# Kernel optimization log

Hardware: AMD Instinct MI355X
Metric: run time of the kernel (lower is better)

Reference implementation:

```python
"""Hybrid bidirectional encoder block (Griffin-style parallel gated merge).

One trunk layer:
  h = RMSNorm(x)
  [u_a | u_b | gate_logits] = h @ W_in            (single combined input projection)
  branch A: centred width-4 depthwise conv -> bidirectional RG-LRU (forward + backward
            scans with separate gate / decay parameters, summed) -> project to D_MODEL
  branch B: multi-scale centred mean pooling (windows 2,4,8,16 on 4 channel groups,
            cumulative-sum form) minus identity -> per-group linear -> per-channel scale
            -> project to D_MODEL
  merge:    m = sigmoid(g_a) * A + sigmoid(g_b) * B ;  x = x + m @ W_out
  ffn:      x = x + W_down(gelu(gate) * val), [gate | val] = centred conv3(RMSNorm(x) @ W_up)
final RMSNorm.

Input  x: (BATCH, SEQ, D_MODEL) float32.  Per-layer parameters carry a leading DEPTH axis.
Output: (BATCH, SEQ, D_MODEL).
"""
import jax, jax.numpy as jnp
from jax import lax

D_MODEL = 1024
BATCH = 4
SEQ = 8192
DEPTH = 1

LRU_WIDTH = D_MODEL * 5 // 4
LRU_HEADS = 10
LRU_HEAD_DIM = LRU_WIDTH // LRU_HEADS
LRU_C = 8.0
LRU_CONV = 4
POOL_WIDTH = D_MODEL
POOL_WINDOWS = (2, 4, 8, 16)
POOL_GROUPS = len(POOL_WINDOWS)
POOL_GROUP_DIM = POOL_WIDTH // POOL_GROUPS
N_BRANCHES = 2
IN_WIDTH = LRU_WIDTH + POOL_WIDTH + N_BRANCHES * D_MODEL
D_FF = D_MODEL * 11 // 4
FFN_CONV = 3
RMS_EPS = 1e-6


def rms_norm(x, g):
    x32 = x.astype(jnp.float32)
    y = x32 * lax.rsqrt(jnp.mean(x32 * x32, axis=-1, keepdims=True) + RMS_EPS)
    return (y * g.astype(jnp.float32)).astype(x.dtype)


def depthwise_conv(x, w, b, left):
    """Depthwise conv over positions. x (B,S,C), w (K,C), b (C); tap k has offset k-left."""
    k_width = w.shape[0]
    s = x.shape[1]
    xp = jnp.pad(x, ((0, 0), (left, k_width - 1 - left), (0, 0)))
    y = b
    for k in range(k_width):
        y = y + w[k] * xp[:, k:k + s]
    return y


def block_diag(x, w, b):
    """Block-diagonal linear map. x (B,S,H*I), w (H,I,J), b (H*J)."""
    bsz, s, _ = x.shape
    h, i, j = w.shape
    y = jnp.einsum('bshi,hij->bshj', x.reshape(bsz, s, h, i), w)
    return y.reshape(bsz, s, h * j) + b


def _lin_combine(left, right):
    a_l, b_l = left
    a_r, b_r = right
    return a_l * a_r, a_r * b_l + b_r


def rglru_direction(xc, wa, ba, wx, bx, lam, reverse):
    """One direction of the RG-LRU. xc (B,S,LRU_WIDTH) -> h (B,S,LRU_WIDTH) float32."""
    x32 = xc.astype(jnp.float32)
    r = jax.nn.sigmoid(block_diag(xc, wa, ba).astype(jnp.float32))
    i = jax.nn.sigmoid(block_diag(xc, wx, bx).astype(jnp.float32))
    log_a = -LRU_C * r * jax.nn.softplus(-lam.astype(jnp.float32))
    a = jnp.exp(log_a)
    b_in = jnp.sqrt(-jnp.expm1(2.0 * log_a)) * (i * x32)
    _, h = lax.associative_scan(_lin_combine, (a, b_in), axis=1, reverse=reverse)
    return h


def multiscale_pool(u):
    """Centred mean over window w per channel group, minus the token. u (B,S,POOL_WIDTH)."""
    bsz, s, width = u.shape
    u32 = u.astype(jnp.float32)
    csum = jnp.concatenate([jnp.zeros((bsz, 1, width), jnp.float32),
                            jnp.cumsum(u32, axis=1)], axis=1)
    t = jnp.arange(s)
    outs = []
    for g, w in enumerate(POOL_WINDOWS):
        sl = slice(g * POOL_GROUP_DIM, (g + 1) * POOL_GROUP_DIM)
        cg = csum[..., sl]
        lo = jnp.clip(t - w // 2, 0, s - 1)
        hi = jnp.clip(t + w // 2 - 1, 0, s - 1)
        win_sum = jnp.take(cg, hi + 1, axis=1) - jnp.take(cg, lo, axis=1)
        count = (hi - lo + 1).astype(jnp.float32)[None, :, None]
        outs.append(win_sum / count - u32[..., sl])
    return jnp.concatenate(outs, axis=-1).astype(u.dtype)


def setup_inputs(seed: int = 0) -> dict:
    key = jax.random.key(seed)
    ks = jax.random.split(key, 32)
    f32 = jnp.float32
    L = DEPTH

    def nrm(k, shape, scale):
        return jax.random.normal(k, shape, f32) * scale

    def gain(k, shape):
        return 1.0 + 0.05 * jax.random.normal(k, shape, f32)

    def lru_lambda(k):
        u = jax.random.uniform(k, (L, LRU_WIDTH), f32, 0.9, 0.999)
        s = u ** (1.0 / LRU_C)
        return jnp.log(s) - jnp.log1p(-s)

    return {
        "x": jax.random.normal(ks[0], (BATCH, SEQ, D_MODEL), f32),
        "g_mix": gain(ks[1], (L, D_MODEL)),
        "w_in": nrm(ks[2], (L, D_MODEL, IN_WIDTH), D_MODEL ** -0.5),
        "b_gate": nrm(ks[3], (L, N_BRANCHES * D_MODEL), 0.01),
        "conv_a_w": nrm(ks[4], (L, LRU_CONV, LRU_WIDTH), LRU_CONV ** -0.5),
        "conv_a_b": nrm(ks[5], (L, LRU_WIDTH), 0.01),
        "wa_f": nrm(ks[6], (L, LRU_HEADS, LRU_HEAD_DIM, LRU_HEAD_DIM), LRU_HEAD_DIM ** -0.5),
        "ba_f": nrm(ks[7], (L, LRU_WIDTH), 0.01),
        "wx_f": nrm(ks[8], (L, LRU_HEADS, LRU_HEAD_DIM, LRU_HEAD_DIM), LRU_HEAD_DIM ** -0.5),
        "bx_f": nrm(ks[9], (L, LRU_WIDTH), 0.01),
        "lam_f": lru_lambda(ks[10]),
        "wa_b": nrm(ks[11], (L, LRU_HEADS, LRU_HEAD_DIM, LRU_HEAD_DIM), LRU_HEAD_DIM ** -0.5),
        "ba_b": nrm(ks[12], (L, LRU_WIDTH), 0.01),
        "wx_b": nrm(ks[13], (L, LRU_HEADS, LRU_HEAD_DIM, LRU_HEAD_DIM), LRU_HEAD_DIM ** -0.5),
        "bx_b": nrm(ks[14], (L, LRU_WIDTH), 0.01),
        "lam_b": lru_lambda(ks[15]),
        "w_pool": nrm(ks[16], (L, POOL_GROUPS, POOL_GROUP_DIM, POOL_GROUP_DIM), POOL_GROUP_DIM ** -0.5),
        "b_pool": nrm(ks[17], (L, POOL_WIDTH), 0.01),
        "pool_scale": gain(ks[18], (L, POOL_WIDTH)),
        "p_a": nrm(ks[19], (L, LRU_WIDTH, D_MODEL), LRU_WIDTH ** -0.5),
        "p_b": nrm(ks[20], (L, POOL_WIDTH, D_MODEL), POOL_WIDTH ** -0.5),
        "w_out": nrm(ks[21], (L, D_MODEL, D_MODEL), D_MODEL ** -0.5),
        "g_ffn": gain(ks[22], (L, D_MODEL)),
        "w_up": nrm(ks[23], (L, D_MODEL, 2 * D_FF), D_MODEL ** -0.5),
        "conv_f_w": nrm(ks[24], (L, FFN_CONV, 2 * D_FF), FFN_CONV ** -0.5),
        "conv_f_b": nrm(ks[25], (L, 2 * D_FF), 0.01),
        "w_down": nrm(ks[26], (L, D_FF, D_MODEL), D_FF ** -0.5),
        "g_final": gain(ks[27], (D_MODEL,)),
    }


def reference(x, g_mix, w_in, b_gate, conv_a_w, conv_a_b, wa_f, ba_f, wx_f, bx_f, lam_f,
              wa_b, ba_b, wx_b, bx_b, lam_b, w_pool, b_pool, pool_scale, p_a, p_b, w_out,
              g_ffn, w_up, conv_f_w, conv_f_b, w_down, g_final):
    for l in range(DEPTH):
        h = rms_norm(x, g_mix[l])
        proj = h @ w_in[l]
        u_a = proj[..., :LRU_WIDTH]
        u_b = proj[..., LRU_WIDTH:LRU_WIDTH + POOL_WIDTH]
        gate_logits = proj[..., LRU_WIDTH + POOL_WIDTH:] + b_gate[l]

        xa = depthwise_conv(u_a, conv_a_w[l], conv_a_b[l], LRU_CONV // 2)
        h_fwd = rglru_direction(xa, wa_f[l], ba_f[l], wx_f[l], bx_f[l], lam_f[l], False)
        h_bwd = rglru_direction(xa, wa_b[l], ba_b[l], wx_b[l], bx_b[l], lam_b[l], True)
        y_a = (h_fwd + h_bwd).astype(x.dtype) @ p_a[l]

        pooled = multiscale_pool(u_b)
        y_b = (block_diag(pooled, w_pool[l], b_pool[l]) * pool_scale[l]) @ p_b[l]

        gates = jax.nn.sigmoid(gate_logits.astype(jnp.float32)).astype(x.dtype)
        merged = gates[..., :D_MODEL] * y_a + gates[..., D_MODEL:] * y_b
        x = x + merged @ w_out[l]

        h = rms_norm(x, g_ffn[l])
        up = depthwise_conv(h @ w_up[l], conv_f_w[l], conv_f_b[l], FFN_CONV // 2)
        act = jax.nn.gelu(up[..., :D_FF], approximate=True) * up[..., D_FF:]
        x = x + act @ w_down[l]
    return rms_norm(x, g_final)
```

## Files before the change

kernel.hip:

```cpp
#include <hip/hip_runtime.h>
#include <cstdio>
#include <cstdint>

#ifndef MK_N_LAUNCHES
#define MK_N_LAUNCHES 1
#endif
namespace pg8 {
#define PG8_LAS __attribute__((address_space(3)))
typedef unsigned short bf16_t;
typedef short bf16x8 __attribute__((ext_vector_type(8)));
typedef float f32x4 __attribute__((ext_vector_type(4)));
typedef unsigned u32x4 __attribute__((ext_vector_type(4)));
constexpr int BM = 256, BK = 64, HALF = 128, HTB = HALF * BK * 2  , STAGE_BYTES = 8 * HTB, NXCD = 8, WGM = 8;

__host__ __device__ __forceinline__ int lds_byte(int r, int c) { const int st = (r >> 4) * 2 + (c >> 5), rr = r & 15, cc = c & 31, ob = rr * 64 + cc * 2; return st * 1024 + (ob ^ (((ob >> 9) & 1) << 5)); }
__host__ __device__ __forceinline__ void stage_rc(int b, int& R, int& C) { const int st = b / 1024, sb = b % 1024, swz = sb ^ (((sb >> 9) & 1) << 5); R = (st >> 1) * 16 + swz / 64; C = (st & 1) * 32 + (swz % 64) / 2; }
__host__ __device__ __forceinline__ int perm32(int rho) { const int n = rho >> 4, i = rho & 15; return 8 * (i >> 2) + 4 * n + (i & 3); }

struct Unit { int pm, pn; };
struct Gemm { const bf16_t* A; const bf16_t* Bt; int M, N, K; };

struct StaticOrder {
    int nM, nN, nwg, G, c;
    __host__ __device__ void init(int M, int N, int G_, int c_) { nM = M / BM; nN = N / BM; nwg = nM * nN; G = G_; c = c_; }
// ... 2 lines not shown
        int wgid = (int)L; { const int q = nwg / NXCD, r = nwg % NXCD, xcd = wgid % NXCD, off = wgid / NXCD; wgid = (xcd < r ? xcd * (q + 1) : r * (q + 1) + (xcd - r) * q) + off; }
        const int nig = WGM * nN, gid = wgid / nig, fm = gid * WGM, gsz = (nM - fm) < WGM ? (nM - fm) : WGM;
        u.pm = fm + ((wgid % nig) % gsz); u.pn = (wgid % nig) / gsz; return true;
    }
    __device__ __forceinline__ void a_ready(const Unit&) const {}
    __device__ __forceinline__ void done(const Unit&) const {}
};

__device__ __forceinline__ unsigned cvt_pk_bf16(float lo, float hi) { unsigned r; asm volatile("v_cvt_pk_bf16_f32 %0, %1, %2" : "=v"(r) : "v"(lo), "v"(hi)); return r; }
__device__ __forceinline__ float bflo(unsigned w) { return __uint_as_float(w << 16); }
__device__ __forceinline__ float bfhi(unsigned w) { return __uint_as_float(w & 0xffff0000u); }
typedef unsigned u32x2 __attribute__((ext_vector_type(2)));
constexpr float LOG2E = 1.4426950408889634f;

struct EpiG1 {
    static constexpr bool PERM = true, AFTER_DRAIN = false, HAS_MID = false; int tmid;
    bf16_t* UA; bf16_t* UB; bf16_t* RAT; bf16_t* GB; const float* rs1; const float* bgate;
    __device__ __forceinline__ void mid(f32x4 (&)[2][2][4][2], const Unit&, int, int, int, int) const {}
    __device__ __forceinline__ void operator()(const f32x4 (&acc)[2][2][4][2], const Unit& u, int wr, int wc, int fr, int fq) const {
        const int row0_ = u.pm * BM + wr * 64 + fr;
        int row0 = row0_; asm volatile("" : "+v"(row0));
        if (u.pn < 9) {
            bf16_t* base; int ldc, colt;
            if (u.pn < 5) { base = UA; ldc = 1280; colt = u.pn * 256; } else { base = UB; ldc = 1024; colt = (u.pn - 5) * 256; }
            const int col0 = colt + wc * 32 + 8 * fq;
#pragma unroll
            for (int ai = 0; ai < 2; ++ai)
#pragma unroll
                for (int m = 0; m < 4; ++m) { const int row = row0 + ai * HALF + m * 16; const float rs = rs1[row]; bf16_t* rowp = base + (size_t)row * ldc + col0;
#pragma unroll
                    for (int bj = 0; bj < 2; ++bj) { const f32x4 v0 = acc[ai][bj][m][0] * rs, v1 = acc[ai][bj][m][1] * rs;
// ... 11 lines not shown
                    float ra[8], gb[8];
#pragma unroll
                    for (int n = 0; n < 2; ++n)
#pragma unroll
                        for (int j = 0; j < 4; ++j) { const float ea = __builtin_amdgcn_exp2f(acc[ai][0][m][n][j] * rs + ba[n][j]); const float eb = fminf(__builtin_amdgcn_exp2f(acc[ai][1][m][n][j] * rs + bb[n][j]), 1e18f);
                            gb[4 * n + j] = __builtin_amdgcn_rcpf(1.0f + eb); ra[4 * n + j] = (1.0f + eb) * __builtin_amdgcn_rcpf(1.0f + ea); }
                    u32x4 w; w.x = cvt_pk_bf16(ra[0], ra[1]); w.y = cvt_pk_bf16(ra[2], ra[3]); w.z = cvt_pk_bf16(ra[4], ra[5]); w.w = cvt_pk_bf16(ra[6], ra[7]);
                    *(u32x4*)((char*)RAT + ((unsigned)row * 1024u + (unsigned)ch0) * 2u) = w;
                    w.x = cvt_pk_bf16(gb[0], gb[1]); w.y = cvt_pk_bf16(gb[2], gb[3]); w.z = cvt_pk_bf16(gb[4], gb[5]); w.w = cvt_pk_bf16(gb[6], gb[7]);
                    *(u32x4*)((char*)GB + ((unsigned)row * 1024u + (unsigned)ch0) * 2u) = w; }
        }
    }
};

struct EpiMerge {
    static constexpr bool PERM = true, AFTER_DRAIN = false, HAS_MID = true; int tmid;
    const bf16_t* RAT; const bf16_t* GB; const float* bc; bf16_t* MG;
    __device__ __forceinline__ void mid(f32x4 (&acc)[2][2][4][2], const Unit& u, int wr, int wc, int fr, int fq) const {
        const int row0_ = u.pm * BM + wr * 64 + fr, col0 = u.pn * BM + wc * 32 + 8 * fq;
        int row0 = row0_; asm volatile("" : "+v"(row0));
#pragma unroll
        for (int ai = 0; ai < 2; ++ai)
#pragma unroll
            for (int m = 0; m < 4; ++m) { const unsigned rb = ((unsigned)(row0 + ai * HALF + m * 16) * 1024u + (unsigned)col0) * 2u;
#pragma unroll
                for (int bj = 0; bj < 2; ++bj) { const u32x4 w = *(const u32x4*)((const char*)RAT + (rb + bj * HALF * 2u));
                    acc[ai][bj][m][0] *= (f32x4){bflo(w.x), bfhi(w.x), bflo(w.y), bfhi(w.y)}; acc[ai][bj][m][1] *= (f32x4){bflo(w.z), bfhi(w.z), bflo(w.w), bfhi(w.w)}; }
                asm volatile("" ::: "memory"); }
    }
    __device__ __forceinline__ void operator()(const f32x4 (&acc)[2][2][4][2], const Unit& u, int wr, int wc, int fr, int fq) const {
        const int row0_ = u.pm * BM + wr * 64 + fr, col0 = u.pn * BM + wc * 32 + 8 * fq;
// ... 5 lines not shown
            for (int n = 0; n < 2; ++n) bv[bj][n] = *(const f32x4*)(bc + col0 + bj * HALF + 4 * n);
#pragma unroll
        for (int ai = 0; ai < 2; ++ai)
#pragma unroll
            for (int m = 0; m < 4; ++m) { const unsigned rb = ((unsigned)(row0 + ai * HALF + m * 16) * 1024u + (unsigned)col0) * 2u;
#pragma unroll
                for (int bj = 0; bj < 2; ++bj) { const u32x4 g = *(const u32x4*)((const char*)GB + (rb + bj * HALF * 2u));
                    const f32x4 v0 = (acc[ai][bj][m][0] + bv[bj][0]) * (f32x4){bflo(g.x), bfhi(g.x), bflo(g.y), bfhi(g.y)}, v1 = (acc[ai][bj][m][1] + bv[bj][1]) * (f32x4){bflo(g.z), bfhi(g.z), bflo(g.w), bfhi(g.w)};
                    u32x4 w; w.x = cvt_pk_bf16(v0[0], v0[1]); w.y = cvt_pk_bf16(v0[2], v0[3]); w.z = cvt_pk_bf16(v1[0], v1[1]); w.w = cvt_pk_bf16(v1[2], v1[3]);
                    *(u32x4*)((char*)MG + (rb + bj * HALF * 2u)) = w; }
                asm volatile("" ::: "memory"); }
    }
};

template <bool WRITE_BF> struct EpiRes {
    static constexpr bool PERM = false, AFTER_DRAIN = false, HAS_MID = false; int tmid;
    const float* xin; float* out; bf16_t* XB; float* PS;
    __device__ __forceinline__ void mid(f32x4 (&)[2][2][4][2], const Unit&, int, int, int, int) const {}
    __device__ __forceinline__ void operator()(const f32x4 (&acc)[2][2][4][2], const Unit& u, int wr, int wc, int fr, int fq) const {
        const int row0_ = u.pm * BM + wr * 64 + fr, col0 = u.pn * BM + wc * 32 + 4 * fq;
        int row0 = row0_; asm volatile("" : "+v"(row0));
#pragma unroll
        for (int ai = 0; ai < 2; ++ai)
#pragma unroll
            for (int m = 0; m < 4; ++m) { const int row = row0 + ai * HALF + m * 16; const unsigned off = (unsigned)row * 1024u + (unsigned)col0; float ss = 0.f;
#pragma unroll
                for (int bj = 0; bj < 2; ++bj)
#pragma unroll
                    for (int n = 0; n < 2; ++n) { const unsigned o = off + bj * HALF + n * 16; const f32x4 x1 = *(const f32x4*)((const char*)xin + o * 4u) + acc[ai][bj][m][n]; *(f32x4*)((char*)out + o * 4u) = x1;
                        ss += (x1[0] * x1[0] + x1[1] * x1[1]) + (x1[2] * x1[2] + x1[3] * x1[3]);
                        if (WRITE_BF) { u32x2 w; w.x = cvt_pk_bf16(x1[0], x1[1]); w.y = cvt_pk_bf16(x1[2], x1[3]); *(u32x2*)((char*)XB + o * 2u) = w; } }
                ss += __shfl_xor(ss, 16); ss += __shfl_xor(ss, 32);
                if (fq == 0) PS[(size_t)row * 16 + u.pn * 4 + wc] = ss; }
    }
};

struct EpiUp {
    static constexpr bool PERM = true, AFTER_DRAIN = false, HAS_MID = false; int tmid;
    const float* PS; bf16_t* UP; int ldc;
    __device__ __forceinline__ void mid(f32x4 (&)[2][2][4][2], const Unit&, int, int, int, int) const {}
    __device__ __forceinline__ void operator()(const f32x4 (&acc)[2][2][4][2], const Unit& u, int wr, int wc, int fr, int fq) const {
        const int row0_ = u.pm * BM + wr * 64 + fr, col0 = u.pn * BM + wc * 32 + 8 * fq;
        int row0 = row0_; asm volatile("" : "+v"(row0));
#pragma unroll
        for (int ai = 0; ai < 2; ++ai)
#pragma unroll
            for (int m = 0; m < 4; ++m) { const int row = row0 + ai * HALF + m * 16; const f32x4* ps = (const f32x4*)(PS + (size_t)row * 16);
                const f32x4 s4 = (ps[0] + ps[1]) + (ps[2] + ps[3]); const float rs = 1.0f / sqrtf(((s4[0] + s4[1]) + (s4[2] + s4[3])) * (1.0f / 1024.0f) + 1e-6f);
                bf16_t* rowp = UP + (size_t)row * ldc + col0;
#pragma unroll
                for (int bj = 0; bj < 2; ++bj) { const f32x4 v0 = acc[ai][bj][m][0] * rs, v1 = acc[ai][bj][m][1] * rs;
                    u32x4 w; w.x = cvt_pk_bf16(v0[0], v0[1]); w.y = cvt_pk_bf16(v0[2], v0[3]); w.z = cvt_pk_bf16(v1[0], v1[1]); w.w = cvt_pk_bf16(v1[2], v1[3]);
                    *(u32x4*)(rowp + bj * HALF) = w; } }
    }
};
template <class Epi, class Sched, bool ALIGN_EPI = false, bool SP2 = false>
__device__ __forceinline__ void gemm_phase(PG8_LAS unsigned char* lds, const Gemm g, const Sched& S, const Epi& E) {
    const int tid = threadIdx.x, wid = __builtin_amdgcn_readfirstlane(tid >> 6), lane = tid & 63, wr = wid >> 2, wc = wid & 3, fr = lane & 15, fq = lane >> 4;
    const int K = g.K, nt = K / BK;
    unsigned voffA[2], voffB[2];
#pragma unroll
    for (int i = 0; i < 2; ++i) { int R, C; stage_rc(tid * 16 + i * 8192, R, C); const int Rb = Epi::PERM ? ((R & ~31) + perm32(R & 31)) : R;
        voffA[i] = (unsigned)(R * K + C) * 2u; voffB[i] = (unsigned)(Rb * K + C) * 2u; }
    const size_t kstep = (size_t)(BK * 2);
    const size_t hstep = (size_t)HALF * K * 2;
    const size_t tstep = 2 * hstep;
    const unsigned ldsw = (unsigned)wid * 1024u;
    const int aoff = lds_byte(wr * 64 + fr, fq * 8), boff = lds_byte(wc * 32 + fr, fq * 8);
#define PG8_SA(b, h) (((b) * 2 + (h)) * HTB)
#define PG8_SB(b, h) ((4 + (b) * 2 + (h)) * HTB)
#define PG8_STAGE(bufoff, gbase, voff) do { _Pragma("unroll") for (int _i = 0; _i < 2; ++_i) \
        __builtin_amdgcn_global_load_lds((const unsigned*)((const char*)(gbase) + (voff)[_i]), (PG8_LAS unsigned*)(lds + (bufoff) + ldsw + _i * 8192), 16, 0, 0); } while (0)
#define PG8_LDA(dst, b, h) do { _Pragma("unroll") for (int m = 0; m < 4; ++m) _Pragma("unroll") for (int k = 0; k < 2; ++k) dst[m][k] = *(const PG8_LAS bf16x8*)(lds + PG8_SA(b, h) + aoff + m * 2048 + k * 1024); } while (0)
#define PG8_LDB(dst, b, h) do { _Pragma("unroll") for (int n = 0; n < 2; ++n) _Pragma("unroll") for (int k = 0; k < 2; ++k) dst[n][k] = *(const PG8_LAS bf16x8*)(lds + PG8_SB(b, h) + boff + n * 2048 + k * 1024); } while (0)
#define PG8_MMA(ai, bj, At, Bt) do { __builtin_amdgcn_s_setprio(1); _Pragma("unroll") for (int m = 0; m < 4; ++m) _Pragma("unroll") for (int n = 0; n < 2; ++n) _Pragma("unroll") for (int k = 0; k < 2; ++k) \
        acc[ai][bj][m][n] = __builtin_amdgcn_mfma_f32_16x16x32_bf16(Bt[n][k], At[m][k], acc[ai][bj][m][n], 0, 0, 0); __builtin_amdgcn_s_setprio(0); } while (0)
#define PG8_WAIT_V(n) asm volatile("s_waitcnt vmcnt(" #n ")" ::: "memory")
#define PG8_WAIT_L(n) asm volatile("s_waitcnt lgkmcnt(" #n ")" ::: "memory")
#define PG8_BAR __builtin_amdgcn_s_barrier()
#define PG8_SCHED __builtin_amdgcn_sched_barrier(0)
    Unit cur, nxt; int ui = 0;
    if (!S.next(0, cur)) return;
    f32x4 acc[2][2][4][2];
#pragma unroll
    for (int a = 0; a < 2; ++a)
#pragma unroll
        for (int b = 0; b < 2; ++b)
#pragma unroll
            for (int m = 0; m < 4; ++m)
#pragma unroll
                for (int n = 0; n < 2; ++n) acc[a][b][m][n] = (f32x4){0.f, 0.f, 0.f, 0.f};
    bf16x8 At[4][2], B0[2][2], B1[2][2];
    const char* cA = (const char*)g.A + (size_t)cur.pm * tstep; const char* cB = (const char*)g.Bt + (size_t)cur.pn * tstep;
    S.a_ready(cur);
    if constexpr (SP2) {
        PG8_STAGE(PG8_SB(0, 0), cB, voffB); PG8_STAGE(PG8_SB(0, 1), cB + hstep, voffB); PG8_STAGE(PG8_SA(0, 0), cA, voffA); PG8_STAGE(PG8_SA(0, 1), cA + hstep, voffA);
        if (wr == 1) PG8_BAR;
        PG8_WAIT_V(2); PG8_BAR;
        PG8_STAGE(PG8_SB(1, 0), cB + kstep, voffB); PG8_STAGE(PG8_SA(1, 0), cA + kstep, voffA); PG8_STAGE(PG8_SB(1, 1), cB + hstep + kstep, voffB);
        PG8_WAIT_V(6); PG8_BAR;
    } else {
        PG8_STAGE(PG8_SB(0, 0), cB, voffB); PG8_STAGE(PG8_SA(0, 0), cA, voffA); PG8_STAGE(PG8_SB(0, 1), cB + hstep, voffB); PG8_STAGE(PG8_SA(0, 1), cA + hstep, voffA);
        if (wr == 1) PG8_BAR;
        PG8_WAIT_V(4); PG8_BAR;
        PG8_STAGE(PG8_SB(1, 0), cB + kstep, voffB); PG8_STAGE(PG8_SA(1, 0), cA + kstep, voffA); PG8_STAGE(PG8_SB(1, 1), cB + hstep + kstep, voffB);
        PG8_WAIT_V(6); PG8_BAR;
// ... 32 lines not shown
            PG8_LDB(B0, 1, 0); PG8_SCHED; PG8_LDA(At, 1, 0); PG8_STAGE(PG8_SA(0, 1), a2 + hstep, voffA);
            PG8_WAIT_L(8); PG8_BAR; PG8_WAIT_L(0); PG8_MMA(0, 0, At, B0); PG8_BAR; PG8_SCHED;
            PG8_LDB(B1, 1, 1); PG8_STAGE(PG8_SB(1, 0), b3, voffB);
            PG8_BAR; PG8_WAIT_L(0); PG8_MMA(0, 1, At, B1); PG8_BAR;
            PG8_LDA(At, 1, 1); PG8_STAGE(PG8_SA(1, 0), a3, voffA);
            PG8_BAR; PG8_WAIT_L(0); PG8_MMA(1, 0, At, B0); PG8_BAR; PG8_SCHED;
            PG8_STAGE(PG8_SB(1, 1), b3 + hstep, voffB);
            PG8_WAIT_V(6); PG8_BAR; PG8_MMA(1, 1, At, B1); PG8_BAR;
            }
        }
        if constexpr (Epi::HAS_MID) { if (part == 0) E.mid(acc, cur, wr, wc, fr, fq); }
        }
        if constexpr (ALIGN_EPI) { if (wr == 0) PG8_BAR; }
        if constexpr (!Epi::AFTER_DRAIN) { E(acc, cur, wr, wc, fr, fq); S.done(cur); }
        if (!has_next) break;
#pragma unroll
        for (int a = 0; a < 2; ++a)
#pragma unroll
            for (int b = 0; b < 2; ++b)
#pragma unroll
                for (int m = 0; m < 4; ++m)
#pragma unroll
                    for (int n = 0; n < 2; ++n) acc[a][b][m][n] = (f32x4){0.f, 0.f, 0.f, 0.f};
        cur = nxt; cA = nA; cB = nB; ++ui;
        if constexpr (ALIGN_EPI) { if (wr == 1) PG8_BAR; }
    }
    PG8_WAIT_V(0);
    if constexpr (!ALIGN_EPI) { if (wr == 0) PG8_BAR; }
    PG8_BAR;
    if constexpr (Epi::AFTER_DRAIN) { E.fused(acc, cur, wr, wc, fr, fq, lds, wid, lane); S.done(cur); }
#undef PG8_SA
#undef PG8_SB
#undef PG8_STAGE
#undef PG8_LDA
#undef PG8_LDB
#undef PG8_MMA
#undef PG8_WAIT_V
#undef PG8_WAIT_L
#undef PG8_BAR
#undef PG8_SCHED
}
}
#ifndef PG8_SP2
#define PG8_SP2 true
#endif
#ifndef PG8_ALIGN
#define PG8_ALIGN true
#endif
constexpr int NWAVES = 8;
constexpr int N_LAUNCHES = MK_N_LAUNCHES;
constexpr int N_PHASES = 13;
constexpr int NB = 4, S = 8192, D = 1024, M = NB * S;
constexpr int LW = 1280, NH = 10, HD = 128, PW = 1024, INW = 4352, FF = 2816, FF2 = 5632, KM = LW + PW  ;
constexpr float EPS = 1e-6f;
constexpr int SEG = 16, NSEG = S / SEG;
constexpr int TC = 256, NCHUNK = S / TC;
constexpr size_t MiB = 1u << 20;
constexpr size_t WS_CTL = 0, CTL_ZERO_BYTES = 64 * 1024;
constexpr size_t OFF_WIN = 1 * MiB;
constexpr size_t OFF_WUP = 10 * MiB;
constexpr size_t OFF_WD = 21 * MiB;
constexpr size_t OFF_BT2 = 27 * MiB;
constexpr size_t OFF_WO = 32 * MiB;
constexpr size_t OFF_WG = 34 * MiB;
constexpr size_t OFF_RS1 = 36 * MiB;
constexpr size_t OFF_BC = OFF_RS1 + 128 * 1024;
constexpr size_t OFF_LAMC = OFF_BC + 4096;
constexpr size_t OFF_PS2 = 38 * MiB;
constexpr size_t OFF_PS3 = 40 * MiB;
constexpr size_t OFF_UA = 48 * MiB;
constexpr size_t OFF_X1B = 48 * MiB;
constexpr size_t OFF_UB = 128 * MiB;
constexpr size_t OFF_MG = 128 * MiB;
constexpr size_t OFF_RAT = 192 * MiB;
constexpr size_t OFF_GB = 256 * MiB;
constexpr size_t OFF_HP = 320 * MiB;
constexpr size_t OFF_XB = 448 * MiB;
constexpr size_t OFF_UP = 112 * MiB;
constexpr size_t OFF_ACT = 288 * MiB;
constexpr size_t WS_NEED = 512 * MiB;
constexpr size_t DO_CAR = 0, DO_HIN = 40 * MiB;
constexpr int CW_TMO = 0, CW_BAR = 4096;
constexpr int RING_OFF = 0, RING_BYTES = 131072;
constexpr int LDSCTL_OFF = RING_BYTES, MISC_OFF = LDSCTL_OFF + 320;
constexpr int LDS_BYTES = 147456;
enum { I_X = 0, I_GMIX, I_WIN, I_BGATE, I_CAW, I_CAB, I_WAF, I_BAF, I_WXF, I_BXF, I_LAMF, I_WAB, I_BAB, I_WXB, I_BXB, I_LAMB,
       I_WPOOL, I_BPOOL, I_PSCALE, I_PA, I_PB, I_WOUT, I_GFFN, I_WUP, I_CFW, I_CFB, I_WDOWN, I_GFINAL, N_IN };

#define GAS __attribute__((address_space(1)))
#define LAS __attribute__((address_space(3)))
typedef unsigned short bf16;
typedef unsigned v4u __attribute__((ext_vector_type(4)));
typedef float f32x4 __attribute__((ext_vector_type(4)));
typedef float f32x2 __attribute__((ext_vector_type(2)));
typedef float f32x16 __attribute__((ext_vector_type(16)));
typedef short bf16x8 __attribute__((ext_vector_type(8)));
typedef GAS unsigned gu32;
#define RLX_AGENT __ATOMIC_RELAXED, __HIP_MEMORY_SCOPE_AGENT
#define LDS_WAIT() asm volatile("s_waitcnt lgkmcnt(0)" ::: "memory")
// ... 316 lines not shown
#pragma unroll 16
            for (int i = 0; i < 64; ++i) { const f32x2 ab = cp[(long)i * sstep]; hp[(long)i * sstep] = h; h = ab.x * h + ab.y; }
            LDS_WAIT(); __builtin_amdgcn_s_barrier(); asm volatile("" ::: "memory");
        }
    }
    {
        const int gt = F.vcu * (NWAVES * 64) + F.tid, NGT = F.G * NWAVES * 64;
        for (int item = gt; item < (M / 16) * (PW / 8); item += NGT) {
            const int g = (item >> 6) & 3, cc = g * 32 + (item & 31), tb = ((item >> 8) << 1) | ((item >> 5) & 1), b = tb / (S / 16), t0 = (tb % (S / 16)) * 16;
            const bf16* ub = (const bf16*)(F.ws + OFF_UB) + (size_t)b * S * PW + cc * 8; bf16* hp = (bf16*)(F.ws + OFF_HP) + (size_t)b * S * KM + LW + cc * 8;
            if (g == 0) pool_item<1>(ub, hp, t0); else if (g == 1) pool_item<2>(ub, hp, t0); else if (g == 2) pool_item<4>(ub, hp, t0); else pool_item<8>(ub, hp, t0);
        }
    }
}

__device__ __forceinline__ void act_phase(Frame& F, int rowbase) {
    const bf16* UP = (const bf16*)(F.ws + OFF_UP); bf16* ACT = (bf16*)(F.ws + OFF_ACT);
    const int gt = F.vcu * (NWAVES * 64) + F.tid, NGT = F.G * NWAVES * 64;
    for (int item = gt; item < (M / 2) * (FF / 8); item += NGT) {
        const int lr = item / (FF / 8), cc = item % (FF / 8), ch = cc * 8, t = (rowbase + lr) % S;
        const int gcol = (ch >> 7) * 256 + (ch & 127);
        f32x4 g0 = *(const GAS f32x4*)(F.in[I_CFB] + ch), g1 = *(const GAS f32x4*)(F.in[I_CFB] + ch + 4), v0 = *(const GAS f32x4*)(F.in[I_CFB] + FF + ch), v1 = *(const GAS f32x4*)(F.in[I_CFB] + FF + ch + 4);
#pragma unroll
        for (int k = 0; k < 3; ++k) { const int tt = t + k - 1; if (tt >= 0 && tt < S) { const bf16* r = UP + (size_t)(lr + k - 1) * FF2 + gcol;
            const v4u xg = *(const GAS v4u*)r, xv = *(const GAS v4u*)(r + 128);
            const float* wg = F.in[I_CFW] + k * FF2 + ch; const float* wv = wg + FF;
            g0 += *(const GAS f32x4*)wg * (f32x4){bflo(xg.x), bfhi(xg.x), bflo(xg.y), bfhi(xg.y)}; g1 += *(const GAS f32x4*)(wg + 4) * (f32x4){bflo(xg.z), bfhi(xg.z), bflo(xg.w), bfhi(xg.w)};
            v0 += *(const GAS f32x4*)wv * (f32x4){bflo(xv.x), bfhi(xv.x), bflo(xv.y), bfhi(xv.y)}; v1 += *(const GAS f32x4*)(wv + 4) * (f32x4){bflo(xv.z), bfhi(xv.z), bflo(xv.w), bfhi(xv.w)}; } }
        float o[8];
#pragma unroll
        for (int j = 0; j < 8; ++j) { const float g = j < 4 ? g0[j] : g1[j - 4], v = j < 4 ? v0[j] : v1[j - 4];
            const float u2 = g * (1.5957691216057308f + 0.07135481627f * g * g);
            o[j] = g * __builtin_amdgcn_rcpf(1.0f + __builtin_amdgcn_exp2f(-LOG2E * u2)) * v; }
        v4u w; w.x = pk2(o[0], o[1]); w.y = pk2(o[2], o[3]); w.z = pk2(o[4], o[5]); w.w = pk2(o[6], o[7]);
        *(GAS v4u*)(ACT + (size_t)(rowbase + lr) * FF + ch) = w;
    }
}

__device__ __forceinline__ void final_phase(Frame& F) {
    const int gw = F.vcu * NWAVES + F.wave, NGW = F.G * NWAVES; const float* PS = (const float*)(F.ws + OFF_PS3);
    f32x4 gv[4];
#pragma unroll
    for (int j = 0; j < 4; ++j) gv[j] = ((const GAS f32x4*)F.in[I_GFINAL])[F.lane + 64 * j];
    for (int m0 = gw * 4; m0 < M; m0 += NGW * 4) {
        f32x4 v[4][4], ps[4][4];
#pragma unroll
        for (int r = 0; r < 4; ++r) { const GAS f32x4* xr = (const GAS f32x4*)(F.out + (size_t)(m0 + r) * D) + F.lane; const GAS f32x4* pr = (const GAS f32x4*)(PS + (size_t)(m0 + r) * 16);
#pragma unroll
            for (int j = 0; j < 4; ++j) { v[r][j] = xr[64 * j]; ps[r][j] = pr[j]; } }
#pragma unroll
// ... 50 lines not shown

        pg8::Gemm g{(const bf16*)(ws + OFF_HP), (const bf16*)(ws + OFF_BT2), M, D, KM}; pg8::StaticOrder So; So.init(M, D, F.G, (int)blockIdx.x);
        pg8::EpiMerge E{LW / 64, (const bf16*)(ws + OFF_RAT), (const bf16*)(ws + OFF_GB), (const float*)(ws + OFF_BC), (bf16*)(ws + OFF_MG)};
#ifndef SKIP5
        pg8::gemm_phase<pg8::EpiMerge, pg8::StaticOrder, PG8_ALIGN, PG8_SP2>(F.lds + RING_OFF, g, So, E);
#endif
    } SEAM(5);
    if (IN(6)) {

        pg8::Gemm g{(const bf16*)(ws + OFF_MG), (const bf16*)(ws + OFF_WO), M, D, D}; pg8::StaticOrder So; So.init(M, D, F.G, (int)blockIdx.x);
        pg8::EpiRes<true> E{0, args.in[I_X], args.out, (bf16*)(ws + OFF_X1B), (float*)(ws + OFF_PS2)};
#ifndef SKIP6
        pg8::gemm_phase<pg8::EpiRes<true>, pg8::StaticOrder, PG8_ALIGN, PG8_SP2>(F.lds + RING_OFF, g, So, E);
#endif
    } SEAM(6);
#pragma unroll 1
    for (int h = 0; h < 2; ++h) {
        if (IN(7 + 2 * h)) {

            pg8::Gemm g{(const bf16*)(ws + OFF_X1B) + (size_t)h * (M / 2) * D, (const bf16*)(ws + OFF_WUP), M / 2, FF2, D}; pg8::StaticOrder So; So.init(M / 2, FF2, F.G, (int)blockIdx.x);
            pg8::EpiUp E{0, (const float*)(ws + OFF_PS2) + (size_t)h * (M / 2) * 16, (bf16*)(ws + OFF_UP), FF2};
#ifndef SKIP7
            pg8::gemm_phase<pg8::EpiUp, pg8::StaticOrder, PG8_ALIGN, PG8_SP2>(F.lds + RING_OFF, g, So, E);
#endif
        } SEAM(7 + 2 * h);
#ifndef SKIP8
        if (IN(8 + 2 * h)) { act_phase(F, h * (M / 2)); } SEAM(8 + 2 * h);
#endif
    }
    if (IN(11)) {

        pg8::Gemm g{(const bf16*)(ws + OFF_ACT), (const bf16*)(ws + OFF_WD), M, D, FF}; pg8::StaticOrder So; So.init(M, D, F.G, (int)blockIdx.x);
        pg8::EpiRes<false> E{0, args.out, args.pad ? (float*)(ws + OFF_UP) : args.out, nullptr, (float*)(ws + OFF_PS3)};
#ifndef SKIP11
        pg8::gemm_phase<pg8::EpiRes<false>, pg8::StaticOrder, PG8_ALIGN, PG8_SP2>(F.lds + RING_OFF, g, So, E);
#endif
    } SEAM(11);
#ifndef SKIP12
    if (IN(12)) { final_phase(F); }
#endif
#undef IN
#undef SEAM
}

extern "C" void kernel_launch(void* const* d_in, const int* in_sizes, int n_in, void* d_out, int out_size, void* d_ws, size_t ws_size, hipStream_t stream) {
    static int grid = 0;
    if (grid == 0) {
        if (n_in != N_IN || in_sizes[0] != M * D || out_size != M * D || ws_size < WS_NEED) { fprintf(stderr, "kernel_launch: unexpected shapes: n_in %d in0 %d out %d ws %zu; nothing launched\n", n_in, n_in > 0 ? in_sizes[0] : -1, out_size, ws_size); grid = -1; return; }
        int dev = 0, cus = 0, per_cu = 0;
        if (hipGetDevice(&dev) != hipSuccess || hipDeviceGetAttribute(&cus, hipDeviceAttributeMultiprocessorCount, dev) != hipSuccess) { grid = -1; return; }
        if (hipFuncSetAttribute((const void*)mk_fwd, hipFuncAttributeMaxDynamicSharedMemorySize, LDS_BYTES) != hipSuccess) { fprintf(stderr, "kernel_launch: hipFuncSetAttribute failed\n"); grid = -1; return; }
        if (hipOccupancyMaxActiveBlocksPerMultiprocessor(&per_cu, (const void*)mk_fwd, NWAVES * 64, LDS_BYTES) != hipSuccess || per_cu < 1) { fprintf(stderr, "kernel_launch: occupancy query says %d blocks per CU\n", per_cu); per_cu = 1; }
        (void)hipGetLastError();
        grid = cus;
    }
    if (grid < 0) return;
    if (hipMemsetAsync((char*)d_ws + WS_CTL, 0, CTL_ZERO_BYTES, stream) != hipSuccess) { fprintf(stderr, "kernel_launch: memset failed\n"); return; }
    Args a{};
    for (int i = 0; i < N_IN; ++i) a.in[i] = (const float*)d_in[i];
    a.out = (float*)d_out; a.ws = (unsigned char*)d_ws;
    if (N_LAUNCHES == 1) { a.ph_lo = 0; a.ph_hi = N_PHASES; a.li = 0; hipLaunchKernelGGL(mk_fwd, dim3(grid), dim3(NWAVES * 64), LDS_BYTES, stream, a); }
    else for (int li = 0; li < N_PHASES; ++li) { a.ph_lo = li; a.ph_hi = li + 1; a.li = li;
#ifdef PROBE_DUP
        if ((PROBE_DUP >> li) & 1) { a.pad = (li == 11); hipLaunchKernelGGL(mk_fwd, dim3(grid), dim3(NWAVES * 64), LDS_BYTES, stream, a); a.pad = 0; }
#endif
        hipLaunchKernelGGL(mk_fwd, dim3(grid), dim3(NWAVES * 64), LDS_BYTES, stream, a); }
    const hipError_t le = hipPeekAtLastError();
    if (le != hipSuccess) fprintf(stderr, "kernel_launch: launch failed: %s\n", hipGetErrorName(le));
}
```

Baseline: 1.814 ms.

## Fuse FFN conv3 and GELU gating into the up-projection GEMM epilogue

The FFN up-projection epilogue now applies the RMS scale, the centred width-3 depthwise conv (using DPP lane rotates and an LDS halo exchange between waves) and the GELU-gated product, then writes bf16 activations directly. The separate bf16 intermediate UP buffer and the two act phases go away, and the up GEMM runs over all rows in one phase. Tile-boundary rows, whose conv needs neighbouring tiles, are written raw in fp32 and patched in a small fixup phase. Separately, the residual GEMM epilogues now preload the residual into the accumulators instead of adding it at store time. The fused epilogue adds an in-epilogue barrier and register pressure.

```diff
diff --git a/kernel.hip b/kernel.hip
--- a/kernel.hip
+++ b/kernel.hip
@@ -40,7 +40,7 @@
 constexpr float LOG2E = 1.4426950408889634f;
 
 struct EpiG1 {
-    static constexpr bool PERM = true, AFTER_DRAIN = false, HAS_MID = false; int tmid;
+    static constexpr bool PERM = true, AFTER_DRAIN = false, HAS_MID = false, INIT_ACC = false; int tmid;
     bf16_t* UA; bf16_t* UB; bf16_t* RAT; bf16_t* GB; const float* rs1; const float* bgate;
     __device__ __forceinline__ void mid(f32x4 (&)[2][2][4][2], const Unit&, int, int, int, int) const {}
     __device__ __forceinline__ void operator()(const f32x4 (&acc)[2][2][4][2], const Unit& u, int wr, int wc, int fr, int fq) const {
@@ -82,7 +82,7 @@
 };
 
 struct EpiMerge {
-    static constexpr bool PERM = true, AFTER_DRAIN = false, HAS_MID = true; int tmid;
+    static constexpr bool PERM = true, AFTER_DRAIN = false, HAS_MID = true, INIT_ACC = false; int tmid;
     const bf16_t* RAT; const bf16_t* GB; const float* bc; bf16_t* MG;
     __device__ __forceinline__ void mid(f32x4 (&acc)[2][2][4][2], const Unit& u, int wr, int wc, int fr, int fq) const {
         const int row0_ = u.pm * BM + wr * 64 + fr, col0 = u.pn * BM + wc * 32 + 8 * fq;
@@ -118,9 +118,20 @@
 };
 
 template <bool WRITE_BF> struct EpiRes {
-    static constexpr bool PERM = false, AFTER_DRAIN = false, HAS_MID = false; int tmid;
+    static constexpr bool PERM = false, AFTER_DRAIN = false, HAS_MID = false, INIT_ACC = true; int tmid;
     const float* xin; float* out; bf16_t* XB; float* PS;
     __device__ __forceinline__ void mid(f32x4 (&)[2][2][4][2], const Unit&, int, int, int, int) const {}
+    __device__ __forceinline__ void init(f32x4 (&acc)[2][2][4][2], const Unit& u, int wr, int wc, int fr, int fq) const {
+        const int row0 = u.pm * BM + wr * 64 + fr, col0 = u.pn * BM + wc * 32 + 4 * fq;
+#pragma unroll
+        for (int ai = 0; ai < 2; ++ai)
+#pragma unroll
+            for (int m = 0; m < 4; ++m) { const unsigned off = (unsigned)(row0 + ai * HALF + m * 16) * 1024u + (unsigned)col0;
+#pragma unroll
+                for (int bj = 0; bj < 2; ++bj)
+#pragma unroll
+                    for (int n = 0; n < 2; ++n) acc[ai][bj][m][n] = *(const f32x4*)((const char*)xin + (off + bj * HALF + n * 16) * 4u); }
+    }
     __device__ __forceinline__ void operator()(const f32x4 (&acc)[2][2][4][2], const Unit& u, int wr, int wc, int fr, int fq) const {
         const int row0_ = u.pm * BM + wr * 64 + fr, col0 = u.pn * BM + wc * 32 + 4 * fq;
         int row0 = row0_; asm volatile("" : "+v"(row0));
@@ -131,7 +142,7 @@
 #pragma unroll
                 for (int bj = 0; bj < 2; ++bj)
 #pragma unroll
-                    for (int n = 0; n < 2; ++n) { const unsigned o = off + bj * HALF + n * 16; const f32x4 x1 = *(const f32x4*)((const char*)xin + o * 4u) + acc[ai][bj][m][n]; *(f32x4*)((char*)out + o * 4u) = x1;
+                    for (int n = 0; n < 2; ++n) { const unsigned o = off + bj * HALF + n * 16; const f32x4 x1 = acc[ai][bj][m][n]; *(f32x4*)((char*)out + o * 4u) = x1;
                         ss += (x1[0] * x1[0] + x1[1] * x1[1]) + (x1[2] * x1[2] + x1[3] * x1[3]);
                         if (WRITE_BF) { u32x2 w; w.x = cvt_pk_bf16(x1[0], x1[1]); w.y = cvt_pk_bf16(x1[2], x1[3]); *(u32x2*)((char*)XB + o * 2u) = w; } }
                 ss += __shfl_xor(ss, 16); ss += __shfl_xor(ss, 32);
@@ -139,23 +150,78 @@
     }
 };
 
-struct EpiUp {
-    static constexpr bool PERM = true, AFTER_DRAIN = false, HAS_MID = false; int tmid;
-    const float* PS; bf16_t* UP; int ldc;
+__device__ __forceinline__ float dpp_ror1(float v) { return __builtin_bit_cast(float, __builtin_amdgcn_update_dpp(0, __builtin_bit_cast(int, v), 0x121, 0xf, 0xf, false)); }
+__device__ __forceinline__ float dpp_ror15(float v) { return __builtin_bit_cast(float, __builtin_amdgcn_update_dpp(0, __builtin_bit_cast(int, v), 0x12f, 0xf, 0xf, false)); }
+struct EpiUpConv {
+    static constexpr bool PERM = true, AFTER_DRAIN = false, HAS_MID = false, INIT_ACC = false; int tmid;
+    const float* PS; const float* cfw; const float* cfb; bf16_t* ACT; float* RAW; PG8_LAS unsigned char* hal;
     __device__ __forceinline__ void mid(f32x4 (&)[2][2][4][2], const Unit&, int, int, int, int) const {}
-    __device__ __forceinline__ void operator()(const f32x4 (&acc)[2][2][4][2], const Unit& u, int wr, int wc, int fr, int fq) const {
-        const int row0_ = u.pm * BM + wr * 64 + fr, col0 = u.pn * BM + wc * 32 + 8 * fq;
+    __device__ __forceinline__ void operator()(f32x4 (&acc)[2][2][4][2], const Unit& u, int wr, int wc, int fr, int fq) const {
+        const int row0_ = u.pm * BM + wr * 64 + fr;
         int row0 = row0_; asm volatile("" : "+v"(row0));
+        const int colt = wc * 32 + 8 * fq;
 #pragma unroll
         for (int ai = 0; ai < 2; ++ai)
 #pragma unroll
-            for (int m = 0; m < 4; ++m) { const int row = row0 + ai * HALF + m * 16; const f32x4* ps = (const f32x4*)(PS + (size_t)row * 16);
-                const f32x4 s4 = (ps[0] + ps[1]) + (ps[2] + ps[3]); const float rs = 1.0f / sqrtf(((s4[0] + s4[1]) + (s4[2] + s4[3])) * (1.0f / 1024.0f) + 1e-6f);
-                bf16_t* rowp = UP + (size_t)row * ldc + col0;
-#pragma unroll
-                for (int bj = 0; bj < 2; ++bj) { const f32x4 v0 = acc[ai][bj][m][0] * rs, v1 = acc[ai][bj][m][1] * rs;
-                    u32x4 w; w.x = cvt_pk_bf16(v0[0], v0[1]); w.y = cvt_pk_bf16(v0[2], v0[3]); w.z = cvt_pk_bf16(v1[0], v1[1]); w.w = cvt_pk_bf16(v1[2], v1[3]);
-                    *(u32x4*)(rowp + bj * HALF) = w; } }
+            for (int m = 0; m < 4; ++m) { const f32x4* ps = (const f32x4*)((const char*)PS + (unsigned)(row0 + ai * HALF + m * 16) * 64u);
+                const f32x4 s4 = (ps[0] + ps[1]) + (ps[2] + ps[3]); const float rs = __builtin_amdgcn_rsqf(((s4[0] + s4[1]) + (s4[2] + s4[3])) * (1.0f / 1024.0f) + 1e-6f);
+#pragma unroll
+                for (int bj = 0; bj < 2; ++bj) { acc[ai][bj][m][0] *= rs; acc[ai][bj][m][1] *= rs; }
+                asm volatile("" : "+v"(acc[ai][0][m][0]), "+v"(acc[ai][0][m][1]), "+v"(acc[ai][1][m][0]), "+v"(acc[ai][1][m][1]));
+                __builtin_amdgcn_sched_barrier(0); }
+        if (wr == 0) { if (fr < 2) {
+#pragma unroll
+            for (int bj = 0; bj < 2; ++bj)
+#pragma unroll
+                for (int n = 0; n < 2; ++n) *(f32x4*)((char*)RAW + ((unsigned)(u.pm * 4 + fr) * 5632u + (unsigned)(u.pn * BM + bj * HALF + colt + 4 * n)) * 4u) = acc[0][bj][0][n]; }
+        } else { if (fr >= 14) {
+#pragma unroll
+            for (int bj = 0; bj < 2; ++bj)
+#pragma unroll
+                for (int n = 0; n < 2; ++n) *(f32x4*)((char*)RAW + ((unsigned)(u.pm * 4 + fr - 12) * 5632u + (unsigned)(u.pn * BM + bj * HALF + colt + 4 * n)) * 4u) = acc[1][bj][3][n]; } }
+        if (fr == 0 || fr == 15) {
+#pragma unroll
+            for (int ai = 0; ai < 2; ++ai) { const int s = 2 * ai + wr, slot = fr ? 4 + s : s;
+#pragma unroll
+                for (int bj = 0; bj < 2; ++bj)
+#pragma unroll
+                    for (int n = 0; n < 2; ++n) *(PG8_LAS f32x4*)(hal + (slot * 256 + bj * HALF + colt + 4 * n) * 4) = (fr ? acc[ai][bj][3][n] : acc[ai][bj][0][n]); } }
+        asm volatile("s_waitcnt lgkmcnt(0)" ::: "memory"); __builtin_amdgcn_s_barrier(); asm volatile("" ::: "memory");
+#pragma unroll
+        for (int bj = 0; bj < 2; ++bj)
+#pragma unroll
+            for (int n = 0; n < 2; ++n) {
+                const unsigned wo = (unsigned)(bj * 2816 + u.pn * 128 + colt + 4 * n) * 4u;
+                const f32x4 w0 = *(const f32x4*)((const char*)cfw + wo), w1 = *(const f32x4*)((const char*)cfw + wo + 5632u * 4u), w2 = *(const f32x4*)((const char*)cfw + wo + 2u * 5632u * 4u), bb = *(const f32x4*)((const char*)cfb + wo);
+#pragma unroll
+                for (int ai = 0; ai < 2; ++ai) { const int s = 2 * ai + wr;
+                    f32x4 hp = (f32x4){0.f, 0.f, 0.f, 0.f}, hn = (f32x4){0.f, 0.f, 0.f, 0.f};
+                    if (s > 0) hp = *(const PG8_LAS f32x4*)(hal + ((4 + s - 1) * 256 + bj * HALF + colt + 4 * n) * 4);
+                    if (s < 3) hn = *(const PG8_LAS f32x4*)(hal + ((s + 1) * 256 + bj * HALF + colt + 4 * n) * 4);
+                    asm volatile("" : "+v"(acc[ai][bj][0][n]), "+v"(acc[ai][bj][1][n]), "+v"(acc[ai][bj][2][n]), "+v"(acc[ai][bj][3][n]));
+                    f32x4 t1[4], t2[4];
+#pragma unroll
+                    for (int m = 0; m < 4; ++m)
+#pragma unroll
+                        for (int j = 0; j < 4; ++j) { t1[m][j] = dpp_ror1(acc[ai][bj][m][n][j]); t2[m][j] = dpp_ror15(acc[ai][bj][m][n][j]); }
+#pragma unroll
+                    for (int m = 0; m < 4; ++m) { const f32x4 pv = (fr == 0) ? (m == 0 ? hp : t1[m > 0 ? m - 1 : 0]) : t1[m], nv = (fr == 15) ? (m == 3 ? hn : t2[m < 3 ? m + 1 : 3]) : t2[m];
+                        acc[ai][bj][m][n] = bb + w0 * pv + w1 * acc[ai][bj][m][n] + w2 * nv; }
+                    asm volatile("" : "+v"(acc[ai][bj][0][n]), "+v"(acc[ai][bj][1][n]), "+v"(acc[ai][bj][2][n]), "+v"(acc[ai][bj][3][n]));
+                    __builtin_amdgcn_sched_barrier(0); } }
+#pragma unroll
+        for (int ai = 0; ai < 2; ++ai)
+#pragma unroll
+            for (int m = 0; m < 4; ++m) { float o[8];
+                asm volatile("" : "+v"(acc[ai][0][m][0]), "+v"(acc[ai][0][m][1]), "+v"(acc[ai][1][m][0]), "+v"(acc[ai][1][m][1]));
+#pragma unroll
+                for (int n = 0; n < 2; ++n)
+#pragma unroll
+                    for (int j = 0; j < 4; ++j) { const float g = acc[ai][0][m][n][j], v = acc[ai][1][m][n][j]; const float u2 = g * (1.5957691216057308f + 0.07135481627f * g * g);
+                        o[4 * n + j] = g * __builtin_amdgcn_rcpf(1.0f + __builtin_amdgcn_exp2f(-LOG2E * u2)) * v; }
+                u32x4 w; w.x = cvt_pk_bf16(o[0], o[1]); w.y = cvt_pk_bf16(o[2], o[3]); w.z = cvt_pk_bf16(o[4], o[5]); w.w = cvt_pk_bf16(o[6], o[7]);
+                *(u32x4*)((char*)ACT + ((unsigned)(row0 + ai * HALF + m * 16) * 2816u + (unsigned)(u.pn * 128 + colt)) * 2u) = w;
+                __builtin_amdgcn_sched_barrier(0); }
     }
 };
 template <class Epi, class Sched, bool ALIGN_EPI = false, bool SP2 = false>
@@ -186,6 +252,8 @@
     Unit cur, nxt; int ui = 0;
     if (!S.next(0, cur)) return;
     f32x4 acc[2][2][4][2];
+    if constexpr (Epi::INIT_ACC) E.init(acc, cur, wr, wc, fr, fq);
+    else {
 #pragma unroll
     for (int a = 0; a < 2; ++a)
 #pragma unroll
@@ -194,6 +262,7 @@
             for (int m = 0; m < 4; ++m)
 #pragma unroll
                 for (int n = 0; n < 2; ++n) acc[a][b][m][n] = (f32x4){0.f, 0.f, 0.f, 0.f};
+    }
     bf16x8 At[4][2], B0[2][2], B1[2][2];
     const char* cA = (const char*)g.A + (size_t)cur.pm * tstep; const char* cB = (const char*)g.Bt + (size_t)cur.pn * tstep;
     S.a_ready(cur);
@@ -256,6 +325,8 @@
         if constexpr (ALIGN_EPI) { if (wr == 0) PG8_BAR; }
         if constexpr (!Epi::AFTER_DRAIN) { E(acc, cur, wr, wc, fr, fq); S.done(cur); }
         if (!has_next) break;
+        if constexpr (Epi::INIT_ACC) E.init(acc, nxt, wr, wc, fr, fq);
+        else {
 #pragma unroll
         for (int a = 0; a < 2; ++a)
 #pragma unroll
@@ -264,6 +335,7 @@
                 for (int m = 0; m < 4; ++m)
 #pragma unroll
                     for (int n = 0; n < 2; ++n) acc[a][b][m][n] = (f32x4){0.f, 0.f, 0.f, 0.f};
+        }
         cur = nxt; cA = nA; cB = nB; ++ui;
         if constexpr (ALIGN_EPI) { if (wr == 1) PG8_BAR; }
     }
@@ -291,7 +363,7 @@
 #endif
 constexpr int NWAVES = 8;
 constexpr int N_LAUNCHES = MK_N_LAUNCHES;
-constexpr int N_PHASES = 13;
+constexpr int N_PHASES = 11;
 constexpr int NB = 4, S = 8192, D = 1024, M = NB * S;
 constexpr int LW = 1280, NH = 10, HD = 128, PW = 1024, INW = 4352, FF = 2816, FF2 = 5632, KM = LW + PW  ;
 constexpr float EPS = 1e-6f;
@@ -318,13 +390,14 @@
 constexpr size_t OFF_GB = 256 * MiB;
 constexpr size_t OFF_HP = 320 * MiB;
 constexpr size_t OFF_XB = 448 * MiB;
-constexpr size_t OFF_UP = 112 * MiB;
+constexpr size_t OFF_RAW = 112 * MiB;
 constexpr size_t OFF_ACT = 288 * MiB;
 constexpr size_t WS_NEED = 512 * MiB;
 constexpr size_t DO_CAR = 0, DO_HIN = 40 * MiB;
 constexpr int CW_TMO = 0, CW_BAR = 4096;
 constexpr int RING_OFF = 0, RING_BYTES = 131072;
 constexpr int LDSCTL_OFF = RING_BYTES, MISC_OFF = LDSCTL_OFF + 320;
+constexpr int HALO_OFF = 135168;
 constexpr int LDS_BYTES = 147456;
 enum { I_X = 0, I_GMIX, I_WIN, I_BGATE, I_CAW, I_CAB, I_WAF, I_BAF, I_WXF, I_BXF, I_LAMF, I_WAB, I_BAB, I_WXB, I_BXB, I_LAMB,
        I_WPOOL, I_BPOOL, I_PSCALE, I_PA, I_PB, I_WOUT, I_GFFN, I_WUP, I_CFW, I_CFB, I_WDOWN, I_GFINAL, N_IN };
@@ -671,26 +744,29 @@
     }
 }
 
-__device__ __forceinline__ void act_phase(Frame& F, int rowbase) {
-    const bf16* UP = (const bf16*)(F.ws + OFF_UP); bf16* ACT = (bf16*)(F.ws + OFF_ACT);
+__device__ __forceinline__ void fixup_phase(Frame& F) {
+    const float* RAW = (const float*)(F.ws + OFF_RAW); bf16* ACT = (bf16*)(F.ws + OFF_ACT);
     const int gt = F.vcu * (NWAVES * 64) + F.tid, NGT = F.G * NWAVES * 64;
-    for (int item = gt; item < (M / 2) * (FF / 8); item += NGT) {
-        const int lr = item / (FF / 8), cc = item % (FF / 8), ch = cc * 8, t = (rowbase + lr) % S;
-        const int gcol = (ch >> 7) * 256 + (ch & 127);
-        f32x4 g0 = *(const GAS f32x4*)(F.in[I_CFB] + ch), g1 = *(const GAS f32x4*)(F.in[I_CFB] + ch + 4), v0 = *(const GAS f32x4*)(F.in[I_CFB] + FF + ch), v1 = *(const GAS f32x4*)(F.in[I_CFB] + FF + ch + 4);
-#pragma unroll
-        for (int k = 0; k < 3; ++k) { const int tt = t + k - 1; if (tt >= 0 && tt < S) { const bf16* r = UP + (size_t)(lr + k - 1) * FF2 + gcol;
-            const v4u xg = *(const GAS v4u*)r, xv = *(const GAS v4u*)(r + 128);
-            const float* wg = F.in[I_CFW] + k * FF2 + ch; const float* wv = wg + FF;
-            g0 += *(const GAS f32x4*)wg * (f32x4){bflo(xg.x), bfhi(xg.x), bflo(xg.y), bfhi(xg.y)}; g1 += *(const GAS f32x4*)(wg + 4) * (f32x4){bflo(xg.z), bfhi(xg.z), bflo(xg.w), bfhi(xg.w)};
-            v0 += *(const GAS f32x4*)wv * (f32x4){bflo(xv.x), bfhi(xv.x), bflo(xv.y), bfhi(xv.y)}; v1 += *(const GAS f32x4*)(wv + 4) * (f32x4){bflo(xv.z), bfhi(xv.z), bflo(xv.w), bfhi(xv.w)}; } }
+    for (int item = gt; item < (M / 256) * 2 * (FF / 8); item += NGT) {
+        const int cc = item % (FF / 8), pr = item / (FF / 8), last = pr & 1, pm = pr >> 1, ch = cc * 8, gcol = (ch >> 7) * 256 + (ch & 127);
+        const float* rp = nullptr; const float* rc; const float* rn = nullptr;
+        if (!last) { if (pm & 31) rp = RAW + (size_t)((pm - 1) * 4 + 3) * FF2; rc = RAW + (size_t)(pm * 4 + 0) * FF2; rn = RAW + (size_t)(pm * 4 + 1) * FF2; }
+        else { rp = RAW + (size_t)(pm * 4 + 2) * FF2; rc = RAW + (size_t)(pm * 4 + 3) * FF2; if ((pm & 31) != 31) rn = RAW + (size_t)((pm + 1) * 4 + 0) * FF2; }
+        f32x4 acc_[2][2];
+#pragma unroll
+        for (int gv = 0; gv < 2; ++gv)
+#pragma unroll
+            for (int hf = 0; hf < 2; ++hf) { const int oc = gv * FF + ch + 4 * hf, pc = gcol + gv * 128 + 4 * hf;
+                f32x4 a = *(const GAS f32x4*)(F.in[I_CFB] + oc) + *(const GAS f32x4*)(F.in[I_CFW] + FF2 + oc) * *(const GAS f32x4*)(rc + pc);
+                if (rp) a += *(const GAS f32x4*)(F.in[I_CFW] + oc) * *(const GAS f32x4*)(rp + pc);
+                if (rn) a += *(const GAS f32x4*)(F.in[I_CFW] + 2 * FF2 + oc) * *(const GAS f32x4*)(rn + pc);
+                acc_[gv][hf] = a; }
         float o[8];
 #pragma unroll
-        for (int j = 0; j < 8; ++j) { const float g = j < 4 ? g0[j] : g1[j - 4], v = j < 4 ? v0[j] : v1[j - 4];
-            const float u2 = g * (1.5957691216057308f + 0.07135481627f * g * g);
+        for (int j = 0; j < 8; ++j) { const float g = acc_[0][j >> 2][j & 3], v = acc_[1][j >> 2][j & 3]; const float u2 = g * (1.5957691216057308f + 0.07135481627f * g * g);
             o[j] = g * __builtin_amdgcn_rcpf(1.0f + __builtin_amdgcn_exp2f(-LOG2E * u2)) * v; }
         v4u w; w.x = pk2(o[0], o[1]); w.y = pk2(o[2], o[3]); w.z = pk2(o[4], o[5]); w.w = pk2(o[6], o[7]);
-        *(GAS v4u*)(ACT + (size_t)(rowbase + lr) * FF + ch) = w;
+        *(GAS v4u*)(ACT + (size_t)(pm * 256 + (last ? 255 : 0)) * FF + ch) = w;
     }
 }
 
@@ -771,30 +847,26 @@
         pg8::gemm_phase<pg8::EpiRes<true>, pg8::StaticOrder, PG8_ALIGN, PG8_SP2>(F.lds + RING_OFF, g, So, E);
 #endif
     } SEAM(6);
-#pragma unroll 1
-    for (int h = 0; h < 2; ++h) {
-        if (IN(7 + 2 * h)) {
-
-            pg8::Gemm g{(const bf16*)(ws + OFF_X1B) + (size_t)h * (M / 2) * D, (const bf16*)(ws + OFF_WUP), M / 2, FF2, D}; pg8::StaticOrder So; So.init(M / 2, FF2, F.G, (int)blockIdx.x);
-            pg8::EpiUp E{0, (const float*)(ws + OFF_PS2) + (size_t)h * (M / 2) * 16, (bf16*)(ws + OFF_UP), FF2};
+    if (IN(7)) {
+        pg8::Gemm g{(const bf16*)(ws + OFF_X1B), (const bf16*)(ws + OFF_WUP), M, FF2, D}; pg8::StaticOrder So; So.init(M, FF2, F.G, (int)blockIdx.x);
+        pg8::EpiUpConv E{0, (const float*)(ws + OFF_PS2), args.in[I_CFW], args.in[I_CFB], (bf16*)(ws + OFF_ACT), (float*)(ws + OFF_RAW), F.lds + HALO_OFF};
 #ifndef SKIP7
-            pg8::gemm_phase<pg8::EpiUp, pg8::StaticOrder, PG8_ALIGN, PG8_SP2>(F.lds + RING_OFF, g, So, E);
-#endif
-        } SEAM(7 + 2 * h);
+        pg8::gemm_phase<pg8::EpiUpConv, pg8::StaticOrder, true, PG8_SP2>(F.lds + RING_OFF, g, So, E);
+#endif
+    } SEAM(7);
 #ifndef SKIP8
-        if (IN(8 + 2 * h)) { act_phase(F, h * (M / 2)); } SEAM(8 + 2 * h);
-#endif
-    }
-    if (IN(11)) {
+    if (IN(8)) { fixup_phase(F); } SEAM(8);
+#endif
+    if (IN(9)) {
 
         pg8::Gemm g{(const bf16*)(ws + OFF_ACT), (const bf16*)(ws + OFF_WD), M, D, FF}; pg8::StaticOrder So; So.init(M, D, F.G, (int)blockIdx.x);
-        pg8::EpiRes<false> E{0, args.out, args.pad ? (float*)(ws + OFF_UP) : args.out, nullptr, (float*)(ws + OFF_PS3)};
-#ifndef SKIP11
+        pg8::EpiRes<false> E{0, args.out, args.pad ? (float*)(ws + 128 * MiB) : args.out, nullptr, (float*)(ws + OFF_PS3)};
+#ifndef SKIP9
         pg8::gemm_phase<pg8::EpiRes<false>, pg8::StaticOrder, PG8_ALIGN, PG8_SP2>(F.lds + RING_OFF, g, So, E);
 #endif
-    } SEAM(11);
-#ifndef SKIP12
-    if (IN(12)) { final_phase(F); }
+    } SEAM(9);
+#ifndef SKIP10
+    if (IN(10)) { final_phase(F); }
 #endif
 #undef IN
 #undef SEAM
@@ -819,7 +891,7 @@
     if (N_LAUNCHES == 1) { a.ph_lo = 0; a.ph_hi = N_PHASES; a.li = 0; hipLaunchKernelGGL(mk_fwd, dim3(grid), dim3(NWAVES * 64), LDS_BYTES, stream, a); }
     else for (int li = 0; li < N_PHASES; ++li) { a.ph_lo = li; a.ph_hi = li + 1; a.li = li;
 #ifdef PROBE_DUP
-        if ((PROBE_DUP >> li) & 1) { a.pad = (li == 11); hipLaunchKernelGGL(mk_fwd, dim3(grid), dim3(NWAVES * 64), LDS_BYTES, stream, a); a.pad = 0; }
+        if ((PROBE_DUP >> li) & 1) { a.pad = (li == 9); hipLaunchKernelGGL(mk_fwd, dim3(grid), dim3(NWAVES * 64), LDS_BYTES, stream, a); a.pad = 0; }
 #endif
         hipLaunchKernelGGL(mk_fwd, dim3(grid), dim3(NWAVES * 64), LDS_BYTES, stream, a); }
     const hipError_t le = hipPeekAtLastError();
```

After: 1.584 ms. 12.7% less time.
